# Kernel optimization log

Hardware: AMD Instinct MI355X
Metric: run time of the kernel (lower is better)

Reference implementation:

```python
"""Hybrid chunk-causal streaming-encoder block (1 layer) with two parallel token mixers.

A: HGRN2 gated linear recurrence with state expansion, computed in chunkwise form.
B: DSA-style sparse attention. A lightweight indexer picks k keys per query, those keys
   are gathered, and attention over them carries a T5 relative-position bias.
Each branch carries a SiLU gate path of its own width. Each branch is projected to D_MODEL,
the branches are merged by per-channel sigmoid gates computed from the normalised input,
and one output projection writes into the residual stream. A final RMSNorm follows.

Inputs : x (BATCH, SEQ, D_MODEL) float32 plus parameters (see setup_inputs).
Output : (BATCH, SEQ, D_MODEL).
"""
import math
import jax, jax.numpy as jnp
from jax import lax

D_MODEL = 2048
BATCH = 1
SEQ = 8192
DEPTH = 1

CHUNK = 64
EPS = 1e-6
A_HEADS = 8
A_HEAD_DIM = 128
A_WIDTH = A_HEADS * A_HEAD_DIM
B_HEADS = 8
B_HEAD_DIM = 128
B_WIDTH = B_HEADS * B_HEAD_DIM
Q_RANK = 512
KV_RANK = 256
IDX_HEADS = 16
IDX_DIM = 128
TOPK_MAX = 256
Q_BLOCK = 128
REL_BUCKETS = 32
REL_MAX_DIST = 128

SPLIT_SIZES = (A_WIDTH, A_WIDTH, A_WIDTH, A_WIDTH,
               Q_RANK, KV_RANK, IDX_DIM, IDX_HEADS, B_WIDTH,
               D_MODEL, D_MODEL)
SPLIT_POINTS = tuple(sum(SPLIT_SIZES[:i + 1]) for i in range(len(SPLIT_SIZES) - 1))
IN_WIDTH = sum(SPLIT_SIZES)


F32 = jnp.float32


def rmsnorm(x, w):
    x32 = x.astype(F32)
    y = x32 * lax.rsqrt(jnp.mean(x32 * x32, axis=-1, keepdims=True) + EPS) * w.astype(F32)
    return y.astype(x.dtype)


def layernorm(x, w, b):
    x32 = x.astype(F32)
    mu = jnp.mean(x32, axis=-1, keepdims=True)
    var = jnp.mean(jnp.square(x32 - mu), axis=-1, keepdims=True)
    y = (x32 - mu) * lax.rsqrt(var + EPS) * w.astype(F32) + b.astype(F32)
    return y.astype(x.dtype)


def t5_bucket(rel):
    half = REL_BUCKETS // 2
    max_exact = half // 2
    base = jnp.where(rel > 0, half, 0)
    n = jnp.abs(rel)
    large = max_exact + (jnp.log(jnp.maximum(n, 1).astype(F32) / max_exact)
                         / math.log(REL_MAX_DIST / max_exact) * (half - max_exact)).astype(jnp.int32)
    large = jnp.minimum(large, half - 1)
    return base + jnp.where(n < max_exact, n, large)


def hgrn2_recurrence(q, k, log_f, v):
    b_, s_, h_, dk = q.shape
    dv = v.shape[-1]
    nc = s_ // CHUNK

    def to_chunks(t):
        return jnp.moveaxis(t.reshape(b_, nc, CHUNK, h_, t.shape[-1]), 1, 0)

    causal = jnp.tril(jnp.ones((CHUNK, CHUNK), bool))

    def step(state, inp):
        q_c, k_c, g_c, v_c = inp
        cum = jnp.cumsum(g_c, axis=1)
        inter = jnp.einsum('bthk,bhkv->bthv', q_c * jnp.exp(cum), state)
        diff = cum[:, :, None] - cum[:, None, :]
        decay = jnp.exp(jnp.where(causal[None, :, :, None, None], diff, -jnp.inf))
        scores = jnp.einsum('bthk,bshk,btshk->bhts', q_c, k_c, decay)
        intra = jnp.einsum('bhts,bshv->bthv', scores, v_c)
        last = cum[:, -1]
        new_state = (jnp.exp(last)[..., None] * state
                     + jnp.einsum('bshk,bshv->bhkv', k_c * jnp.exp(last[:, None] - cum), v_c))
        return new_state, inter + intra

    init = jnp.zeros((b_, h_, dk, dv), F32)
    _, out = lax.scan(step, init, (to_chunks(q), to_chunks(k), to_chunks(log_f), to_chunks(v)))
    return jnp.moveaxis(out, 0, 1).reshape(b_, s_, h_, dv)


def hgrn2_branch(a_q, a_f, a_i, a_g, lb, gnorm_w):
    b_, s_, _ = a_q.shape
    shp = (b_, s_, A_HEADS, A_HEAD_DIM)
    q = (jax.nn.silu(a_q.astype(F32)) * A_HEAD_DIM ** -0.5).reshape(shp)
    f = lb + (1.0 - lb) * jax.nn.sigmoid(a_f.astype(F32))
    k = (1.0 - f).reshape(shp)
    log_f = jnp.log(f).reshape(shp)
    v = a_i.astype(F32).reshape(shp)
    o = hgrn2_recurrence(q, k, log_f, v)
    o = rmsnorm(o, gnorm_w).reshape(b_, s_, A_WIDTH)
    return (o * jax.nn.silu(a_g.astype(F32))).astype(a_q.dtype)


def dsa_branch(c_q, c_kv, k_idx_raw, w_idx_raw, b_g, q_norm_w, kv_norm_w, w_uq, w_qidx,
               w_ukv, kidx_norm_w, kidx_norm_b, rel_bias, topk):
    b_, s_, _ = c_q.shape
    nb = s_ // Q_BLOCK
    cq = rmsnorm(c_q, q_norm_w)
    q = (cq @ w_uq).reshape(b_, s_, B_HEADS, B_HEAD_DIM)
    q_idx = (cq @ w_qidx).reshape(b_, s_, IDX_HEADS, IDX_DIM)
    kv = (rmsnorm(c_kv, kv_norm_w) @ w_ukv).reshape(b_, s_, B_HEADS, 2 * B_HEAD_DIM)
    k, v = kv[..., :B_HEAD_DIM], kv[..., B_HEAD_DIM:]
    k_idx = layernorm(k_idx_raw, kidx_norm_w, kidx_norm_b).astype(F32)
    w_idx = w_idx_raw.astype(F32) * (IDX_HEADS ** -0.5 * IDX_DIM ** -0.5)
    key_chunk = jnp.arange(s_) // CHUNK
    bias_table = rel_bias.astype(F32)

    def to_blocks(t):
        return jnp.moveaxis(t.reshape((b_, nb, Q_BLOCK) + t.shape[2:]), 1, 0)

    def attend_block(inp):
        q_blk, qi_blk, wi_blk, t0 = inp
        t_pos = t0 + jnp.arange(Q_BLOCK)
        rel_scores = jax.nn.relu(jnp.einsum('bthd,bsd->bths', qi_blk.astype(F32), k_idx))
        score = jnp.einsum('bths,bth->bts', rel_scores, wi_blk)
        visible = key_chunk[None, :] <= (t_pos // CHUNK)[:, None]
        score = jnp.where(visible[None], score, -jnp.inf)
        top_val, top_idx = lax.top_k(score, topk)
        valid = jnp.isfinite(top_val)
        k_sel = jax.vmap(lambda kk, ii: kk[ii])(k, top_idx)
        v_sel = jax.vmap(lambda vv, ii: vv[ii])(v, top_idx)
        logits = jnp.einsum('bthd,btkhd->bthk', q_blk, k_sel).astype(F32) * B_HEAD_DIM ** -0.5
        bias = jnp.moveaxis(bias_table[t5_bucket(top_idx - t_pos[None, :, None])], -1, 2)
        logits = jnp.where(valid[:, :, None, :], logits + bias, -jnp.inf)
        probs = jax.nn.softmax(logits, axis=-1).astype(v.dtype)
        return jnp.einsum('bthk,btkhd->bthd', probs, v_sel)

    out = lax.map(attend_block, (to_blocks(q), to_blocks(q_idx), to_blocks(w_idx),
                                 jnp.arange(nb, dtype=jnp.int32) * Q_BLOCK))
    out = jnp.moveaxis(out, 0, 1).reshape(b_, s_, B_WIDTH)
    return out * jax.nn.silu(b_g)


def setup_inputs(seed: int = 0) -> dict:
    key = jax.random.key(seed)
    ks = jax.random.split(key, 20)
    nrm = lambda k, shape, scale: jax.random.normal(k, shape, F32) * scale
    return {
        'x': nrm(ks[0], (BATCH, SEQ, D_MODEL), 1.0),
        'norm_w': 1.0 + nrm(ks[1], (DEPTH, D_MODEL), 0.02),
        'w_in': nrm(ks[2], (DEPTH, D_MODEL, IN_WIDTH), D_MODEL ** -0.5),
        'lb_table': nrm(ks[3], (DEPTH + 1, A_WIDTH), 0.1),
        'gnorm_a': 1.0 + nrm(ks[4], (DEPTH, A_HEAD_DIM), 0.02),
        'q_norm_w': 1.0 + nrm(ks[5], (DEPTH, Q_RANK), 0.02),
        'kv_norm_w': 1.0 + nrm(ks[6], (DEPTH, KV_RANK), 0.02),
        'w_uq': nrm(ks[7], (DEPTH, Q_RANK, B_WIDTH), Q_RANK ** -0.5),
        'w_qidx': nrm(ks[8], (DEPTH, Q_RANK, IDX_HEADS * IDX_DIM), Q_RANK ** -0.5),
        'w_ukv': nrm(ks[9], (DEPTH, KV_RANK, 2 * B_WIDTH), KV_RANK ** -0.5),
        'kidx_norm_w': 1.0 + nrm(ks[10], (DEPTH, IDX_DIM), 0.02),
        'kidx_norm_b': nrm(ks[11], (DEPTH, IDX_DIM), 0.02),
        'w_pa': nrm(ks[12], (DEPTH, A_WIDTH, D_MODEL), A_WIDTH ** -0.5),
        'w_pb': nrm(ks[13], (DEPTH, B_WIDTH, D_MODEL), B_WIDTH ** -0.5),
        'w_out': nrm(ks[14], (DEPTH, D_MODEL, D_MODEL), D_MODEL ** -0.5),
        'rel_bias': nrm(ks[15], (REL_BUCKETS, B_HEADS), 0.5),
        'final_norm_w': 1.0 + nrm(ks[16], (D_MODEL,), 0.02),
    }


def reference(x, norm_w, w_in, lb_table, gnorm_a, q_norm_w, kv_norm_w, w_uq, w_qidx, w_ukv,
              kidx_norm_w, kidx_norm_b, w_pa, w_pb, w_out, rel_bias, final_norm_w):
    s_ = x.shape[1]
    topk = min(TOPK_MAX, s_ // 4)
    lb_all = jnp.cumsum(jax.nn.softmax(lb_table.astype(F32), axis=0), axis=0)
    for layer in range(DEPTH):
        h = rmsnorm(x, norm_w[layer])
        proj = h @ w_in[layer]
        (a_q, a_f, a_i, a_g, c_q, c_kv, k_idx_raw, w_idx_raw, b_g, m_a, m_b) = jnp.split(
            proj, SPLIT_POINTS, axis=-1)
        y_a = hgrn2_branch(a_q, a_f, a_i, a_g, lb_all[layer], gnorm_a[layer])
        y_b = dsa_branch(c_q, c_kv, k_idx_raw, w_idx_raw, b_g, q_norm_w[layer], kv_norm_w[layer],
                         w_uq[layer], w_qidx[layer], w_ukv[layer], kidx_norm_w[layer],
                         kidx_norm_b[layer], rel_bias, topk)
        merged = (jax.nn.sigmoid(m_a) * (y_a @ w_pa[layer])
                  + jax.nn.sigmoid(m_b) * (y_b @ w_pb[layer]))
        x = x + merged @ w_out[layer]
    return rmsnorm(x, final_norm_w)
```

## Files before the change

kernel.hip:

```cpp
#include <hip/hip_runtime.h>
#include <cstdio>

#define LAS __attribute__((address_space(3)))
#define GAS __attribute__((address_space(1)))
typedef unsigned short bf16;
typedef short bf16x8 __attribute__((ext_vector_type(8)));
typedef short s16x4 __attribute__((ext_vector_type(4)));
typedef float f32x4 __attribute__((ext_vector_type(4)));
typedef float f32x2 __attribute__((ext_vector_type(2)));
typedef float f32x16 __attribute__((ext_vector_type(16)));
typedef unsigned u32x4 __attribute__((ext_vector_type(4)));
typedef unsigned u32x2 __attribute__((ext_vector_type(2)));

namespace pg8 {
constexpr int BM = 256, BK = 64, HALF = 128, HTB = HALF * BK * 2, STAGE_BYTES = 8 * HTB, NXCD = 8, WGM = 8;
__device__ __forceinline__ int lds_byte(int r, int c) { const int st = (r >> 4) * 2 + (c >> 5), rr = r & 15, cc = c & 31, ob = rr * 64 + cc * 2; return st * 1024 + (ob ^ (((ob >> 9) & 1) << 5)); }
__device__ __forceinline__ void stage_rc(int b, int& R, int& C) { const int st = b / 1024, sb = b % 1024, swz = sb ^ (((sb >> 9) & 1) << 5); R = (st >> 1) * 16 + swz / 64; C = (st & 1) * 32 + (swz % 64) / 2; }
__device__ __forceinline__ int perm32(int rho) { const int n = rho >> 4, i = rho & 15; return 8 * (i >> 2) + 4 * n + (i & 3); }
struct Unit { int pm, pn, sub; };
struct TileOrder {
    int nM, nN, nwg, G, c;
    __device__ void init(int M, int N, int G_, int c_) { nM = M / BM; nN = N / BM; nwg = nM * nN; G = G_; c = c_; }
    __device__ bool tile(int i, int& pm, int& pn) const {
        const long L = (long)i * G + c; if (L >= nwg) return false;
// ... 75 lines not shown
            PG8_LDB(B1, 0, 1); PG8_STAGE(PG8_SB(0, 0), b2, voffB);
            PG8_BAR; PG8_WAIT_L(0); PG8_MMA(0, 1, At, B1); PG8_BAR;
            PG8_LDA(At, 0, 1); PG8_STAGE(PG8_SA(0, 0), a2, voffA);
            PG8_BAR; PG8_WAIT_L(0); PG8_MMA(1, 0, At, B0); PG8_BAR; PG8_SCHED;
            PG8_STAGE(PG8_SB(0, 1), b2 + hstepB, voffB);
            PG8_WAIT_V(6); PG8_BAR; PG8_MMA(1, 1, At, B1); PG8_BAR;
            PG8_LDB(B0, 1, 0); PG8_SCHED; PG8_LDA(At, 1, 0); PG8_STAGE(PG8_SA(0, 1), a2 + hstepA, voffA);
            PG8_WAIT_L(8); PG8_BAR; PG8_WAIT_L(0); PG8_MMA(0, 0, At, B0); PG8_BAR; PG8_SCHED;
            PG8_LDB(B1, 1, 1); PG8_STAGE(PG8_SB(1, 0), b3, voffB);
            PG8_BAR; PG8_WAIT_L(0); PG8_MMA(0, 1, At, B1); PG8_BAR;
            PG8_LDA(At, 1, 1); PG8_STAGE(PG8_SA(1, 0), a3, voffA);
            PG8_BAR; PG8_WAIT_L(0); PG8_MMA(1, 0, At, B0); PG8_BAR; PG8_SCHED;
            PG8_STAGE(PG8_SB(1, 1), b3 + hstepB, voffB);
            PG8_WAIT_V(6); PG8_BAR; PG8_MMA(1, 1, At, B1); PG8_BAR;
            }
        }
        if constexpr (ALIGN_EPI) { if (wr == 0) PG8_BAR; }
        E(acc, cur, wr, wc, fr, fq);
        if (!has_next) break;
        if (!S.keep(cur)) {
#pragma unroll
            for (int a = 0; a < 2; ++a)
#pragma unroll
                for (int b = 0; b < 2; ++b)
#pragma unroll
                    for (int m = 0; m < 4; ++m)
#pragma unroll
                        for (int n = 0; n < 2; ++n) acc[a][b][m][n] = (f32x4){0.f, 0.f, 0.f, 0.f};
        }
        cur = nxt; cA = nA; cB = nB; ++ui;
        if constexpr (ALIGN_EPI) { if (wr == 1) PG8_BAR; }
    }
    PG8_WAIT_V(0);
    if constexpr (!ALIGN_EPI) { if (wr == 0) PG8_BAR; }
    PG8_BAR;
#undef PG8_SA
#undef PG8_SB
#undef PG8_STAGE
#undef PG8_LDA
#undef PG8_LDB
#undef PG8_MMA
#undef PG8_WAIT_V
#undef PG8_WAIT_L
#undef PG8_BAR
#undef PG8_SCHED
}
}

#ifndef PROBE_REP
#define PROBE_REP -1
#endif
#define REP(k) for (int _r = 0; _r < ((k) == PROBE_REP ? 2 : 1); ++_r)
constexpr int S_ = 8192, D_ = 2048, AW = 1024, QR = 512, KVR = 256, IDXD = 128, IDXH = 16, BH = 8, TOPK = 256, CHUNK = 64, NCH = S_ / CHUNK;
constexpr int IN_W = 10128, NIN = 10240;
constexpr float EPS = 1e-6f;
constexpr int NWAVES = 8, NTHR = 512;

constexpr size_t MiB = 1u << 20;
constexpr size_t WS_CTL = 0, CTL_ZERO_BYTES = 1 * MiB;
constexpr size_t WS_LB = 1 * MiB;
constexpr size_t WS_NCNT = 1 * MiB + 64 * 1024;
constexpr size_t WS_DLAST = 1 * MiB + 128 * 1024;
constexpr size_t WS_WIDX = 2 * MiB;
constexpr size_t WS_WQ = 4 * MiB;
constexpr size_t WS_WUV = 8 * MiB;
constexpr size_t WS_WPA = 9 * MiB, WS_WPB = 13 * MiB;
constexpr size_t WS_WOUT = 17 * MiB;
constexpr size_t WS_QA = 25 * MiB;
constexpr size_t WS_G = 41 * MiB;
constexpr size_t WS_VA = 73 * MiB;
constexpr size_t WS_GA = 89 * MiB;
constexpr size_t WS_GB = 105 * MiB;
constexpr size_t WS_SA = 121 * MiB;
constexpr size_t WS_SB = 153 * MiB;
constexpr size_t WS_RAW = 185 * MiB;
constexpr size_t WS_H = 217 * MiB;
constexpr size_t WS_CQN = 217 * MiB, WS_CKVN = 225 * MiB, WS_KIDX = 229 * MiB, WS_IDX = 231 * MiB;
constexpr size_t WS_WIN = 249 * MiB;
constexpr size_t WS_QABS = 249 * MiB;
constexpr size_t WS_SPT = 281 * MiB;
constexpr size_t WS_END = 313 * MiB;
constexpr int RS_WORD = 65536;
constexpr int CW_BAR = 4096;

typedef __bf16 bf16x2_t __attribute__((ext_vector_type(2)));
typedef short s16x2 __attribute__((ext_vector_type(2)));
__device__ __forceinline__ unsigned pk2(float lo, float hi) { const f32x2 v = {lo, hi}; return __builtin_bit_cast(unsigned, __builtin_convertvector(v, bf16x2_t)); }
__device__ __forceinline__ unsigned f2bf(float f) { return pk2(f, 0.f) & 0xffffu; }
__device__ __forceinline__ unsigned pk2_relu(float lo, float hi) { const f32x2 v = {lo, hi}; const s16x2 z = {0, 0};
    return __builtin_bit_cast(unsigned, __builtin_elementwise_max(__builtin_bit_cast(s16x2, __builtin_convertvector(v, bf16x2_t)), z)); }
__device__ __forceinline__ float bf2f(unsigned short b) { return __builtin_bit_cast(float, ((unsigned)b) << 16); }
__device__ __forceinline__ float bflo(unsigned w) { return __builtin_bit_cast(float, w << 16); }
__device__ __forceinline__ float bfhi(unsigned w) { return __builtin_bit_cast(float, w & 0xffff0000u); }
__device__ __forceinline__ float wave_sum(float v) {
#pragma unroll
    for (int o = 1; o < 64; o <<= 1) v += __shfl_xor(v, o);
    return v;
}
__device__ __forceinline__ float sigmoidf_(float x) { return __builtin_amdgcn_rcpf(1.0f + __expf(-x)); }
__device__ __forceinline__ float siluf_(float x) { return x * __builtin_amdgcn_rcpf(1.0f + __expf(-x)); }
#define LDS_WAIT() asm volatile("s_waitcnt lgkmcnt(0)" ::: "memory")
#define VM_WAIT() asm volatile("s_waitcnt vmcnt(0)" ::: "memory")

#define XB_TMO      128
#define XB_XCNT(j)  (256  + 64 * (j))
#define XB_XSUB(j)  (1280 + 64 * (j))
#define XB_XGEN(j)  (2304 + 64 * (j))
#define XB_TOP      3328
#define XB_TOPGEN   3392
#define XCD_BAR_WORDS 3456
#define XB_SPIN_CAP (1u << 22)
__device__ __forceinline__ unsigned xb_ld(unsigned* p)              { return __hip_atomic_load(p, __ATOMIC_RELAXED, __HIP_MEMORY_SCOPE_AGENT); }
__device__ __forceinline__ unsigned xb_add(unsigned* p, unsigned v) { return __hip_atomic_fetch_add(p, v, __ATOMIC_RELAXED, __HIP_MEMORY_SCOPE_AGENT); }
__device__ __forceinline__ unsigned xb_xcc_id() { return (unsigned)__builtin_amdgcn_s_getreg((3 << 11) | 20) & 0xFu; }
#define XB_SPIN(cond, bar) do { unsigned _sp = 0; while (cond) { __builtin_amdgcn_s_sleep(1); \
    if ((++_sp & 255u) == 0u) { if (xb_ld(&(bar)[XB_TMO])) break; if (_sp > XB_SPIN_CAP) { atomicAdd(&(bar)[XB_TMO], 1u); break; } } } } while (0)
struct XcdBarrier { unsigned* bar; unsigned x; volatile LAS unsigned* st; };
__device__ __forceinline__ XcdBarrier xcd_barrier_post(unsigned* bar, volatile LAS unsigned* st) {
    XcdBarrier b; b.bar = bar; b.x = xb_xcc_id(); b.st = st;
    if (threadIdx.x == 0) (void)xb_add(&bar[XB_XCNT(b.x)], 1u);
    return b;
}
__device__ __forceinline__ void xcd_barrier_complete(unsigned* bar, unsigned x, unsigned& nloc, unsigned& nx) {
    const unsigned G = gridDim.x * gridDim.y * gridDim.z;
    unsigned sum, cnt, mine, sp = 0u;
    for (;;) {
        sum = 0u; cnt = 0u; mine = 0u;
#pragma unroll
        for (unsigned j = 0; j < 16; ++j) { const unsigned c = xb_ld(&bar[XB_XCNT(j)]); sum += c; cnt += (c > 0u) ? 1u : 0u; mine = (j == x) ? c : mine; }
        if (sum == G) break;
        __builtin_amdgcn_s_sleep(1);
        if ((++sp & 255u) == 0u) { if (xb_ld(&bar[XB_TMO])) break; if (sp > XB_SPIN_CAP) { atomicAdd(&bar[XB_TMO], 1u); break; } }
    }
    nloc = mine > 0u ? mine : 1u; nx = cnt > 0u ? cnt : 1u;
}
__device__ __forceinline__ void xcd_barrier(const XcdBarrier& b) {
    asm volatile("s_waitcnt vmcnt(0)" ::: "memory");
    __syncthreads();
    if (threadIdx.x == 0) {
        unsigned* bar = b.bar;
        __builtin_amdgcn_s_waitcnt(0);
        unsigned nloc = b.st[0], nx = b.st[1];
        if (nloc == 0u) { xcd_barrier_complete(bar, b.x, nloc, nx); b.st[0] = nloc; b.st[1] = nx; }
        const unsigned old = xb_add(&bar[XB_XSUB(b.x)], 1u);
        const unsigned gen = old / nloc;
        if (old + 1u == (gen + 1u) * nloc) {
            __builtin_amdgcn_fence(__ATOMIC_RELEASE, "agent");
            asm volatile("s_waitcnt vmcnt(0)" ::: "memory");
            const unsigned og = xb_add(&bar[XB_TOP], 1u);
            const unsigned tg = og / nx;
            if (og + 1u == (tg + 1u) * nx) xb_add(&bar[XB_TOPGEN], 1u);
            else XB_SPIN(xb_ld(&bar[XB_TOPGEN]) == tg, bar);
            __builtin_amdgcn_fence(__ATOMIC_ACQUIRE, "agent");
            xb_add(&bar[XB_XGEN(b.x)], 1u);
            asm volatile("s_waitcnt vmcnt(0)" ::: "memory");
        } else {
            XB_SPIN(xb_ld(&bar[XB_XGEN(b.x)]) == gen, bar);
            __builtin_amdgcn_fence(__ATOMIC_ACQUIRE, "agent");
            asm volatile("s_waitcnt vmcnt(0)" ::: "memory");
        }
    }
    __syncthreads();
}

struct Args {
    const float *x, *norm_w, *w_in, *lb_table, *gnorm_a, *q_norm_w, *kv_norm_w, *w_uq, *w_qidx, *w_ukv, *kidx_norm_w, *kidx_norm_b, *w_pa, *w_pb, *w_out, *rel_bias, *final_norm_w;
// ... 298 lines not shown
            f32x4 lg[2] = {{0.f, 0.f, 0.f, 0.f}, {0.f, 0.f, 0.f, 0.f}};
#pragma unroll
            for (int ks = 0; ks < 8; ++ks)
#pragma unroll
                for (int T = 0; T < 2; ++T) { const bf16x8 kf = *(const LAS bf16x8*)(size_t)(aqk[ks & 3] + 256 * (ks >> 2) + 8192 * T);
                    lg[T] = __builtin_amdgcn_mfma_f32_16x16x32_bf16(kf, qf[ks], lg[T], 0, 0, 0); }
            float mx = -INFINITY;
#pragma unroll
            for (int T = 0; T < 2; ++T)
#pragma unroll
                for (int r = 0; r < 4; ++r) { const int j = 32 * ch + 16 * T + 4 * fq + r; float v = lg[T][r] + bv[T][r];
                    v = (j < n) ? v : -INFINITY; lg[T][r] = v; mx = fmaxf(mx, v); }
            mx = fmaxf(mx, __shfl_xor(mx, 16)); mx = fmaxf(mx, __shfl_xor(mx, 32));
            const float m_new = fmaxf(m_run, mx), scale = __expf(m_run - m_new);
            float sm = 0.f;
#pragma unroll
            for (int T = 0; T < 2; ++T)
#pragma unroll
                for (int r = 0; r < 4; ++r) { const float p = __expf(lg[T][r] - m_new); lg[T][r] = p; sm += p; }
            sm += __shfl_xor(sm, 16); sm += __shfl_xor(sm, 32);
            l_run = l_run * scale + sm; m_run = m_new;
            bf16x8 pf; { const unsigned w0 = pk2(lg[0][0], lg[0][1]), w1 = pk2(lg[0][2], lg[0][3]), w2 = pk2(lg[1][0], lg[1][1]), w3 = pk2(lg[1][2], lg[1][3]);
                pf = __builtin_bit_cast(bf16x8, (u32x4){w0, w1, w2, w3}); }
            if (__any(scale != 1.f)) {
#pragma unroll
                for (int ct = 0; ct < 16; ++ct) oa[ct] *= scale; }
#pragma unroll
            for (int ct = 0; ct < 16; ++ct) {
                const s16x4 lo = __builtin_bit_cast(s16x4, __builtin_amdgcn_ds_read_tr16_b64_v4i16((LAS s16x4*)(size_t)(apv[ct & 7] + 256 * (ct >> 3))));
                const s16x4 hi = __builtin_bit_cast(s16x4, __builtin_amdgcn_ds_read_tr16_b64_v4i16((LAS s16x4*)(size_t)(apv[ct & 7] + 256 * (ct >> 3) + 8192)));
                const bf16x8 cf = {lo[0], lo[1], lo[2], lo[3], hi[0], hi[1], hi[2], hi[3]};
                oa[ct] = __builtin_amdgcn_mfma_f32_16x16x32_bf16(cf, pf, oa[ct], 0, 0, 0);
            }
            LDS_WAIT();
        }
        if (fr < BH) { const float inv = __builtin_amdgcn_rcpf(l_run); bf16* o = OL + (size_t)t * 2048 + fr * 256 + 4 * fq;
#pragma unroll
            for (int ct = 0; ct < 16; ++ct) { u32x2 pw; pw.x = pk2(oa[ct][0] * inv, oa[ct][1] * inv); pw.y = pk2(oa[ct][2] * inv, oa[ct][3] * inv); *(u32x2*)(o + 16 * ct) = pw; } }
    }
}

__device__ __forceinline__ unsigned fkey(float f) { const unsigned u = __builtin_bit_cast(unsigned, f); return (u & 0x80000000u) ? ~u : (u | 0x80000000u); }
__device__ __forceinline__ void lds_add_u32(LAS unsigned* p, unsigned v) { asm volatile("ds_add_u32 %0, %1" :: "v"((unsigned)(size_t)p), "v"(v) : "memory"); }
constexpr int IX_KBUF = 65536, IX_CAP = 512;
__device__ __noinline__ void select_slow(const float* sc, int nvis, LAS int* idxrow, LAS unsigned* hist, int lane) {
    unsigned prefix = 0u; int need = TOPK;
#pragma unroll 1
    for (int pass = 0; pass < 4; ++pass) {
        const int shift = 24 - 8 * pass;
#pragma unroll
        for (int j = 0; j < 4; ++j) hist[lane * 4 + j] = 0u;
        LDS_WAIT();
        const unsigned himask = pass == 0 ? 0u : (0xffffffffu << (shift + 8));
        for (int i = lane; i < nvis; i += 64) { const unsigned kk = fkey(sc[i]); if ((kk & himask) == (prefix & himask)) __hip_atomic_fetch_add(&hist[(kk >> shift) & 255u], 1u, __ATOMIC_RELAXED, __HIP_MEMORY_SCOPE_WORKGROUP); }
        LDS_WAIT();
        unsigned cnt[4]; unsigned tl = 0u;
#pragma unroll
        for (int j = 0; j < 4; ++j) { cnt[j] = hist[lane * 4 + j]; tl += cnt[j]; }
        unsigned incl = tl;
#pragma unroll
        for (int o = 1; o < 64; o <<= 1) { const unsigned v = __shfl_down(incl, o); if (lane + o < 64) incl += v; }
        unsigned above = incl - tl;
        int dsel = -1; unsigned asel = 0u;
#pragma unroll
        for (int j = 3; j >= 0; --j) { if (dsel < 0 && above < (unsigned)need && above + cnt[j] >= (unsigned)need) { dsel = lane * 4 + j; asel = above; } above += cnt[j]; }
        const unsigned long long bal = __ballot(dsel >= 0);
        const int src = __ffsll((long long)bal) - 1;
        const int d = __shfl(dsel, src); const unsigned ab = __shfl(asel, src);
        need -= (int)ab; prefix |= ((unsigned)d) << shift;
    }
    int base = 0, eqseen = 0;
    for (int i0 = 0; i0 < nvis; i0 += 64) {
        const int i = i0 + lane; const unsigned kk = fkey(sc[i]);
        const bool gt = kk > prefix, eq = kk == prefix;
        const unsigned long long beq = __ballot(eq);
        const unsigned long long lt_mask = (1ull << lane) - 1ull;
        const int eqrank = eqseen + __popcll(beq & lt_mask);
        const bool sel = gt || (eq && eqrank < need);
        const unsigned long long bs = __ballot(sel);
        if (sel) idxrow[base + __popcll(bs & lt_mask)] = i;
        base += __popcll(bs); eqseen += __popcll(beq);
    }
}
__device__ __forceinline__ void p4_indexer(const Ctx& C, const Args& a, float* SCall) {
    unsigned char* ws = a.ws;
    const bf16* QIDX = (const bf16*)(ws + WS_RAW); const char* KIDXb = (const char*)(ws + WS_KIDX); const float* WIDX = (const float*)(ws + WS_WIDX);
    LAS int* sidx = (LAS int*)(C.lds + AT_SIDX) + C.wave * 256;
    float* SC = SCall + (size_t)C.wg * (8 * 8192);
    LAS unsigned* HIST = (LAS unsigned*)C.lds;
    LAS unsigned char* KBUF = C.lds + IX_KBUF;
    const int tid = C.tid, lane = C.lane, w = C.wave, quad = w & 1, kg = w >> 1, r16 = lane & 15, kq = lane >> 4;
    for (int ti = C.wg; ti < 1024; ti += C.G) {
        const int tile = (ti < 256) ? ti : (ti < 512) ? 767 - ti : (ti < 768) ? ti : 1791 - ti;
        const int q0 = tile * 8, nvis = ((q0 >> 6) + 1) * CHUNK;
        if (nvis <= TOPK) {
            for (int j = lane; j < TOPK; j += 64) sidx[j] = j < nvis ? j : 0;
            LDS_WAIT(); __syncthreads();
            attn_one(C, a, q0 + w, nvis);
            LDS_WAIT(); __syncthreads();
            continue;
        }
        for (int i = tid; i < 8 * 2048; i += NTHR) HIST[i] = 0u;
        bf16x8 af[4][4];
#pragma unroll
        for (int j = 0; j < 4; ++j) {
            const bf16* qp = QIDX + (size_t)(q0 + 4 * quad + j) * 2048 + r16 * 128 + 8 * kq;
#pragma unroll
            for (int ks = 0; ks < 4; ++ks) af[j][ks] = *(const bf16x8*)(qp + 32 * ks);
        }
        u32x4 wA[2][2];
        { const int grp = r16 >> 2, mem = r16 & 3;
          const f32x4 wv = mem < 2 ? *(const f32x4*)(WIDX + (size_t)(q0 + 4 * quad + 2 * (grp & 1) + mem) * IDXH + 4 * kq) : (f32x4){0.f, 0.f, 0.f, 0.f};
          const unsigned w01 = pk2(wv[0], wv[1]), w23 = pk2(wv[2], wv[3]);
#pragma unroll
          for (int p = 0; p < 2; ++p)
#pragma unroll
              for (int T = 0; T < 2; ++T) { const bool on = (grp == 2 * T + p) && mem < 2;
                  wA[p][T] = (u32x4){(on && mem == 0) ? w01 : 0u, (on && mem == 0) ? w23 : 0u, (on && mem == 1) ? w01 : 0u, (on && mem == 1) ? w23 : 0u}; } }
        const int ntile = nvis >> 5, nstep = (ntile + 3) >> 2;
        const unsigned soffA = (unsigned)((16 * quad + (lane >> 4)) * 256 + (((lane & 15) ^ (lane >> 4)) << 4));
#define IX_STAGE(step_, buf_) do { const int kt_ = 4 * (step_) + kg; if (kt_ < ntile) { const char* sb_ = KIDXb + (size_t)kt_ * 8192; unsigned so_ = soffA; asm volatile("" : "+v"(so_));   \
            _Pragma("unroll") for (int i_ = 0; i_ < 4; ++i_) { \
            __builtin_amdgcn_global_load_lds((const unsigned*)(sb_ + ((so_ ^ (unsigned)(64 * i_)) + (unsigned)(1024 * i_))), (LAS unsigned*)(KBUF + (buf_) * 32768 + kg * 8192 + (4 * quad + i_) * 1024), 16, 0, 0); } } } while (0)
        const unsigned flane = (unsigned)((4 * quad + 2 * (kq & 1)) * 8192 + 16 * (kq >> 1) + r16);
        LAS unsigned* const hlane = HIST + (4 * quad + 2 * (kq & 1)) * 2048;
#define IX_FLUSH(yv, kt_) do { if ((kt_) < ntile) { _Pragma("unroll") for (int j = 0; j < 2; ++j) { float* scb_ = SC + (size_t)((kt_) * 32 + j * 8192); scb_[flane] = yv[j]; \
            const unsigned bin = fkey(yv[j]) >> 20; lds_add_u32(hlane + j * 2048 + (bin >> 1), 1u << (16 * (bin & 1u))); } } } while (0)
        IX_STAGE(0, 0);
        VM_WAIT(); LDS_WAIT(); __builtin_amdgcn_s_barrier();
        float yp[2] = {0.f, 0.f};
        for (int step = 0; step < nstep; ++step) {
            if (step > 0) IX_FLUSH(yp, 4 * (step - 1) + kg);
            if (step + 1 < nstep) IX_STAGE(step + 1, (step + 1) & 1);
            const unsigned tb = (unsigned)(size_t)(KBUF + (step & 1) * 32768 + kg * 8192) + (unsigned)(r16 * 256 + ((kq ^ r16) << 4));
            bf16x8 bfr[2][4];
#pragma unroll
            for (int T = 0; T < 2; ++T)
#pragma unroll
                for (int ks = 0; ks < 4; ++ks) bfr[T][ks] = *(const LAS bf16x8*)(size_t)((tb ^ (unsigned)(64 * ks)) + 4096 * T);
            f32x4 acc[4][2];
#pragma unroll
            for (int j = 0; j < 4; ++j)
#pragma unroll
                for (int T = 0; T < 2; ++T) acc[j][T] = (f32x4){0.f, 0.f, 0.f, 0.f};
#pragma unroll
            for (int ks = 0; ks < 4; ++ks)
#pragma unroll
                for (int j = 0; j < 4; ++j)
#pragma unroll
                    for (int T = 0; T < 2; ++T) acc[j][T] = __builtin_amdgcn_mfma_f32_16x16x32_bf16(af[j][ks], bfr[T][ks], acc[j][T], 0, 0, 0);
            f32x4 y = {0.f, 0.f, 0.f, 0.f};
#pragma unroll
            for (int p = 0; p < 2; ++p)
#pragma unroll
                for (int T = 0; T < 2; ++T) { const f32x4 xa = acc[2 * p][T], xb = acc[2 * p + 1][T];
                    const u32x4 fr4 = {pk2_relu(xa.x, xa.y), pk2_relu(xa.z, xa.w), pk2_relu(xb.x, xb.y), pk2_relu(xb.z, xb.w)};
                    y = __builtin_amdgcn_mfma_f32_16x16x32_bf16(__builtin_bit_cast(bf16x8, wA[p][T]), __builtin_bit_cast(bf16x8, fr4), y, 0, 0, 0); }
            yp[0] = y.x; yp[1] = y.y;
            VM_WAIT(); LDS_WAIT(); __builtin_amdgcn_s_barrier();
        }
        IX_FLUSH(yp, 4 * (nstep - 1) + kg);
        VM_WAIT(); LDS_WAIT();
        __builtin_amdgcn_s_barrier();
#undef IX_STAGE
#undef IX_FLUSH
        for (int rep_q = 0; rep_q < (PROBE_REP == 42 ? 2 : 1); ++rep_q)
        {
            const float* sc = SC + (size_t)w * 8192; LAS int* idxrow = sidx; const unsigned long long lt_mask = (1ull << lane) - 1ull;
            LAS unsigned* hq = HIST + w * 2048;
            unsigned tl = 0u;
#pragma unroll 8
            for (int i = 0; i < 32; ++i) { const unsigned v = hq[lane * 32 + ((i + lane) & 31)]; tl += (v & 0xffffu) + (v >> 16); }
            unsigned incl = tl;
#pragma unroll
            for (int o = 1; o < 64; o <<= 1) { const unsigned v = __shfl_down(incl, o); if (lane + o < 64) incl += v; }
            const unsigned above_l = incl - tl;
            const unsigned long long own = __ballot(above_l < (unsigned)TOPK && above_l + tl >= (unsigned)TOPK);
            const int lo = __ffsll((long long)own) - 1;
            const unsigned above_o = __shfl(above_l, lo);
            const unsigned vw = hq[lo * 32 + (lane >> 1)]; const unsigned cb = (lane & 1) ? (vw >> 16) : (vw & 0xffffu);
            unsigned incl2 = cb;
#pragma unroll
            for (int o = 1; o < 64; o <<= 1) { const unsigned v = __shfl_down(incl2, o); if (lane + o < 64) incl2 += v; }
            const unsigned above_b = above_o + incl2 - cb;
            const unsigned long long ownb = __ballot(above_b < (unsigned)TOPK && above_b + cb >= (unsigned)TOPK);
            const int lb = __ffsll((long long)ownb) - 1;
            const int b1 = lo * 64 + lb; const unsigned ab1 = __shfl(above_b, lb), cn1 = __shfl(cb, lb);
            if (cn1 > (unsigned)IX_CAP) { __builtin_amdgcn_fence(__ATOMIC_ACQUIRE, "agent"); VM_WAIT(); select_slow(sc, nvis, idxrow, hq, lane); }
            else {
                LAS unsigned* cand = (LAS unsigned*)KBUF + w * (2 * IX_CAP);
                const auto scrs = __builtin_amdgcn_make_buffer_rsrc((void*)sc, 0, 8192 * 4, 0x00020000);
                const unsigned klo = (unsigned)b1 << 20, khi = klo + (1u << 20);
                int selbase = 0, cbase = 0;
                for (int i0 = 0; i0 < nvis; i0 += 2048) {
                    f32x4 v[8];
#pragma unroll
                    for (int j = 0; j < 8; ++j) v[j] = __builtin_bit_cast(f32x4, __builtin_amdgcn_raw_buffer_load_b128(scrs, (unsigned)(((i0 + j * 256 + 4 * lane) & 8191) * 4), 0, 16));
#pragma unroll
                    for (int j = 0; j < 8; ++j) { const int e0 = i0 + j * 256 + 4 * lane; const bool valid = e0 < nvis;
#pragma unroll
                        for (int e = 0; e < 4; ++e) { const unsigned kk = fkey(v[j][e]);
                            const bool ge = valid && kk >= klo; const bool sel = ge && (b1 < 4095) && kk >= khi, cd = ge && !sel;
                            const unsigned long long bs = __ballot(sel), bc = __ballot(cd);
                            if (sel) idxrow[selbase + __popcll(bs & lt_mask)] = e0 + e;
                            if (cd) { const int pos = cbase + __popcll(bc & lt_mask); cand[2 * pos] = kk; cand[2 * pos + 1] = (unsigned)(e0 + e); }
                            selbase += __popcll(bs); cbase += __popcll(bc); } }
                }
                LDS_WAIT();
                const int nc = (int)cn1; int need = TOPK - (int)ab1;
                LAS unsigned* h2 = hq;
                unsigned prefix = klo;
#pragma unroll 1
                for (int pass = 0; pass < 3; ++pass) {
                    const int shift = pass == 0 ? 12 : pass == 1 ? 4 : 0; const unsigned dmask = pass == 2 ? 15u : 255u; const unsigned himask = 0xffffffffu << (pass == 0 ? 20 : pass == 1 ? 12 : 4);
#pragma unroll
                    for (int j = 0; j < 4; ++j) h2[lane * 4 + j] = 0u;
                    LDS_WAIT();
                    for (int i = lane; i < nc; i += 64) { const unsigned kk = cand[2 * i]; if ((kk & himask) == (prefix & himask)) __hip_atomic_fetch_add(&h2[(kk >> shift) & dmask], 1u, __ATOMIC_RELAXED, __HIP_MEMORY_SCOPE_WORKGROUP); }
                    LDS_WAIT();
                    unsigned cnt[4]; unsigned tl2 = 0u;
#pragma unroll
                    for (int j = 0; j < 4; ++j) { cnt[j] = h2[lane * 4 + j]; tl2 += cnt[j]; }
                    unsigned inc3 = tl2;
#pragma unroll
                    for (int o = 1; o < 64; o <<= 1) { const unsigned v2 = __shfl_down(inc3, o); if (lane + o < 64) inc3 += v2; }
                    unsigned above = inc3 - tl2; int dsel = -1; unsigned asel = 0u;
#pragma unroll
                    for (int j = 3; j >= 0; --j) { if (dsel < 0 && above < (unsigned)need && above + cnt[j] >= (unsigned)need) { dsel = lane * 4 + j; asel = above; } above += cnt[j]; }
                    const unsigned long long bal = __ballot(dsel >= 0); const int src = __ffsll((long long)bal) - 1;
                    const int d = __shfl(dsel, src); const unsigned ab = __shfl(asel, src);
                    need -= (int)ab; prefix |= ((unsigned)d) << shift;
                }
                int eqseen = 0;
                for (int i0 = 0; i0 < nc; i0 += 64) {
                    const int i = i0 + lane; const bool vi = i < nc; const unsigned kk = vi ? cand[2 * i] : 0u;
                    const bool gt = vi && kk > prefix, eq = vi && kk == prefix;
                    const unsigned long long beq = __ballot(eq);
                    const int eqrank = eqseen + __popcll(beq & lt_mask);
                    const bool sel = gt || (eq && eqrank < need);
                    const unsigned long long bs = __ballot(sel);
                    if (sel) idxrow[selbase + __popcll(bs & lt_mask)] = (int)cand[2 * i + 1];
                    selbase += __popcll(bs); eqseen += __popcll(beq);
                }
            }
        }
        VM_WAIT(); LDS_WAIT(); __syncthreads();
        attn_one(C, a, q0 + w, TOPK);
        LDS_WAIT(); __syncthreads();
    }
}

__device__ __forceinline__ void p4_hgrn_out(const Ctx& C, const Args& a, const bool do_store) {
    unsigned char* ws = a.ws;
    const float* G = (const float*)(ws + WS_G); bf16* QA = (bf16*)(ws + WS_QA); const bf16* VA = (const bf16*)(ws + WS_VA); const bf16* GA = (const bf16*)(ws + WS_GA);
    const bf16* SPT = (const bf16*)(ws + WS_SPT);
    LAS unsigned char* QI = C.lds;
    LAS unsigned char* QM = QI + 64 * R128;
    LAS unsigned char* KM = QM + 64 * R128;
    LAS unsigned char* vT = KM + 64 * R128;
    LAS unsigned char* SCb = vT + 128 * R64;
    LAS float* segtot = (LAS float*)(SCb + 64 * R64);
    LAS float* rsp = segtot + 8 * 128;
    const int tid = C.tid, lane = C.lane, w = C.wave, fr = lane & 15, fq = lane >> 4;
    for (int it = C.wg; it < NCH * BH; it += C.G) {
        const int c = it >> 3, h = it & 7;
        bf16x8 sfr[4][4];
        { const bf16* sp0 = SPT + (size_t)it * 16384 + (size_t)(64 * (w & 1) + fr) * 128 + 8 * fq;
#pragma unroll
          for (int ks = 0; ks < 4; ++ks)
#pragma unroll
              for (int ni = 0; ni < 4; ++ni) sfr[ks][ni] = *(const bf16x8*)(sp0 + (size_t)(16 * ni) * 128 + 32 * ks); }
        unsigned short gav[4][4];
#pragma unroll
        for (int r = 0; r < 4; ++r)
#pragma unroll
            for (int ni = 0; ni < 4; ++ni) gav[r][ni] = GA[(size_t)(c * CHUNK + 16 * (w >> 1) + 4 * fq + r) * AW + h * 128 + 64 * (w & 1) + 16 * ni + fr];
        {
            const int k2 = tid & 63, seg = tid >> 6, t0 = c * CHUNK + seg * 8;
            f32x2 g[8], cum[8]; f32x2 run = {0.f, 0.f};
#pragma unroll
            for (int i = 0; i < 8; ++i) { g[i] = *(const f32x2*)(G + (size_t)(t0 + i) * AW + h * 128 + 2 * k2); run += g[i]; cum[i] = run; }
            unsigned qv[8];
#pragma unroll
            for (int i = 0; i < 8; ++i) qv[i] = *(const unsigned*)(QA + (size_t)(t0 + i) * AW + h * 128 + 2 * k2);
            segtot[seg * 128 + 2 * k2] = run.x; segtot[seg * 128 + 2 * k2 + 1] = run.y;
            { const int v = tid & 127, sg = tid >> 7, tv = c * CHUNK + sg * 16; unsigned vp[8];
#pragma unroll
              for (int i = 0; i < 8; ++i) vp[i] = (unsigned)VA[(size_t)(tv + 2 * i) * AW + h * 128 + v] | ((unsigned)VA[(size_t)(tv + 2 * i + 1) * AW + h * 128 + v] << 16);
              *(LAS u32x4*)(vT + v * R64 + sg * 32) = (u32x4){vp[0], vp[1], vp[2], vp[3]}; *(LAS u32x4*)(vT + v * R64 + sg * 32 + 16) = (u32x4){vp[4], vp[5], vp[6], vp[7]}; }
            __syncthreads();
            f32x2 pre = {0.f, 0.f}, cmid = {0.f, 0.f};
#pragma unroll
            for (int s2 = 0; s2 < 8; ++s2) { const f32x2 st = {segtot[s2 * 128 + 2 * k2], segtot[s2 * 128 + 2 * k2 + 1]}; if (s2 < seg) pre += st; if (s2 < 4) cmid += st; }
#pragma unroll
            for (int i = 0; i < 8; ++i) {
                const f32x2 cm = cum[i] + pre; const float q0 = bflo(qv[i]), q1 = bfhi(qv[i]);
                const int row = seg * 8 + i;
                *(LAS unsigned*)(QI + row * R128 + 4 * k2) = pk2(q0 * __expf(cm.x), q1 * __expf(cm.y));
                *(LAS unsigned*)(QM + row * R128 + 4 * k2) = pk2(q0 * __expf(cm.x - cmid.x), q1 * __expf(cm.y - cmid.y));
                *(LAS unsigned*)(KM + row * R128 + 4 * k2) = pk2(-expm1f(g[i].x) * __expf(cmid.x - cm.x), -expm1f(g[i].y) * __expf(cmid.y - cm.y));
            }
        }
        __syncthreads();
        const int tt = w >> 1;
        {
            f32x4 sa[2] = {{0.f, 0.f, 0.f, 0.f}, {0.f, 0.f, 0.f, 0.f}};
#pragma unroll
            for (int ks = 0; ks < 4; ++ks) {
                const bf16x8 qf = *(const LAS bf16x8*)(QM + (16 * tt + fr) * R128 + (32 * ks + 8 * fq) * 2);
#pragma unroll
                for (int si = 0; si < 2; ++si) { const bf16x8 kf = *(const LAS bf16x8*)(KM + (16 * (2 * (w & 1) + si) + fr) * R128 + (32 * ks + 8 * fq) * 2);
                    sa[si] = __builtin_amdgcn_mfma_f32_16x16x32_bf16(qf, kf, sa[si], 0, 0, 0); }
            }
#pragma unroll
            for (int si = 0; si < 2; ++si)
#pragma unroll
                for (int r = 0; r < 4; ++r) { const int t = 16 * tt + 4 * fq + r, s = 16 * (2 * (w & 1) + si) + fr;
                    *(LAS unsigned short*)(SCb + t * R64 + s * 2) = (unsigned short)f2bf(s <= t ? sa[si][r] : 0.f); }
        }
        __syncthreads();
        f32x4 acc[4];
#pragma unroll
        for (int ni = 0; ni < 4; ++ni) acc[ni] = (f32x4){0.f, 0.f, 0.f, 0.f};
        {
#pragma unroll
            for (int ks = 0; ks < 4; ++ks) {
                const bf16x8 qf = *(const LAS bf16x8*)(QI + (16 * tt + fr) * R128 + (32 * ks + 8 * fq) * 2);
#pragma unroll
                for (int ni = 0; ni < 4; ++ni) acc[ni] = __builtin_amdgcn_mfma_f32_16x16x32_bf16(qf, sfr[ks][ni], acc[ni], 0, 0, 0);
            }
#pragma unroll
            for (int ks = 0; ks < 2; ++ks) {
                const bf16x8 pf = *(const LAS bf16x8*)(SCb + (16 * tt + fr) * R64 + (32 * ks + 8 * fq) * 2);
#pragma unroll
                for (int ni = 0; ni < 4; ++ni) { const bf16x8 vf = *(const LAS bf16x8*)(vT + (64 * (w & 1) + 16 * ni + fr) * R64 + (32 * ks + 8 * fq) * 2);
                    acc[ni] = __builtin_amdgcn_mfma_f32_16x16x32_bf16(pf, vf, acc[ni], 0, 0, 0); }
            }
        }
        float ss[4];
#pragma unroll
        for (int r = 0; r < 4; ++r) { float s = 0.f;
#pragma unroll
            for (int ni = 0; ni < 4; ++ni) s += acc[ni][r] * acc[ni][r];
            s += __shfl_xor(s, 1); s += __shfl_xor(s, 2); s += __shfl_xor(s, 4); s += __shfl_xor(s, 8); ss[r] = s; }
        if (fr == 0) {
#pragma unroll
            for (int r = 0; r < 4; ++r) rsp[(16 * tt + 4 * fq + r) * 2 + (w & 1)] = ss[r]; }
        __syncthreads();
#pragma unroll
        for (int r = 0; r < 4; ++r) {
            const int tl = 16 * tt + 4 * fq + r; const float rstd = rsqrtf((rsp[tl * 2] + rsp[tl * 2 + 1]) * (1.f / 128.f) + EPS);
            const size_t rowoff = (size_t)(c * CHUNK + tl) * AW + h * 128;
#pragma unroll
            for (int ni = 0; ni < 4; ++ni) { const int v = 64 * (w & 1) + 16 * ni + fr;
                const unsigned short yv = (unsigned short)f2bf(acc[ni][r] * rstd * a.gnorm_a[v] * bf2f(gav[r][ni])); if (do_store) QA[rowoff + v] = yv; }
        }
        __syncthreads();
    }
}

struct SchedUV {
    pg8::TileOrder T; const char* Ab; const char* Bb;
    __device__ __forceinline__ bool next(int i, pg8::Unit& u) const { u.sub = 0; return T.tile(i, u.pm, u.pn); }
    __device__ __forceinline__ const char* A(const pg8::Unit& u) const { return Ab + ((size_t)u.pm * 256 * 2048 + (size_t)u.pn * 512) * 2; }
    __device__ __forceinline__ const char* B(const pg8::Unit& u) const { return Bb + (size_t)u.pn * 256 * 512 * 2; }
    __device__ __forceinline__ bool keep(const pg8::Unit&) const { return false; }
};
struct EpiUV {
    unsigned char* ws;
    __device__ __forceinline__ void operator()(f32x4 (&acc)[2][2][4][2], const pg8::Unit& u, int wr, int wc, int fr, int fq) const {
        bf16* O = (bf16*)(ws + WS_GB);
        EPI_FOREACH({ const u32x4 gv = *(const u32x4*)(O + (size_t)row * AW + col); u32x4 w;
            w.x = pk2(v0[0] * bflo(gv.x), v0[1] * bfhi(gv.x)); w.y = pk2(v0[2] * bflo(gv.y), v0[3] * bfhi(gv.y)); w.z = pk2(v1[0] * bflo(gv.z), v1[1] * bfhi(gv.z)); w.w = pk2(v1[2] * bflo(gv.w), v1[3] * bfhi(gv.w));
            *(u32x4*)(O + (size_t)row * AW + col) = w; })
    }
};
struct SchedMerge {
    pg8::TileOrder T; const char* Aa; const char* Ab; const char* Ba; const char* Bb;
    __device__ __forceinline__ bool next(int i, pg8::Unit& u) const { u.sub = i & 1; return T.tile(i >> 1, u.pm, u.pn); }
    __device__ __forceinline__ const char* A(const pg8::Unit& u) const { return (u.sub ? Ab : Aa) + (size_t)u.pm * 256 * AW * 2; }
    __device__ __forceinline__ const char* B(const pg8::Unit& u) const { return (u.sub ? Bb : Ba) + (size_t)u.pn * 256 * AW * 2; }
    __device__ __forceinline__ bool keep(const pg8::Unit& u) const { return u.sub == 0; }
};
struct EpiMerge {
    unsigned char* ws;
    __device__ __forceinline__ void operator()(f32x4 (&acc)[2][2][4][2], const pg8::Unit& u, int wr, int wc, int fr, int fq) const {
        const bf16* SA = (const bf16*)(ws + WS_SA); bf16* SB = (bf16*)(ws + WS_SB);
        if (u.sub == 0) {
            EPI_FOREACH({ const u32x4 av = *(const u32x4*)(SA + (size_t)row * D_ + col); const u32x4 bv = *(const u32x4*)(SB + (size_t)row * D_ + col);
                v0[0] *= bflo(av.x) * __builtin_amdgcn_rcpf(bflo(bv.x)); v0[1] *= bfhi(av.x) * __builtin_amdgcn_rcpf(bfhi(bv.x)); v0[2] *= bflo(av.y) * __builtin_amdgcn_rcpf(bflo(bv.y)); v0[3] *= bfhi(av.y) * __builtin_amdgcn_rcpf(bfhi(bv.y));
                v1[0] *= bflo(av.z) * __builtin_amdgcn_rcpf(bflo(bv.z)); v1[1] *= bfhi(av.z) * __builtin_amdgcn_rcpf(bfhi(bv.z)); v1[2] *= bflo(av.w) * __builtin_amdgcn_rcpf(bflo(bv.w)); v1[3] *= bfhi(av.w) * __builtin_amdgcn_rcpf(bfhi(bv.w)); })
        } else {
            EPI_FOREACH({ const u32x4 bv = *(const u32x4*)(SB + (size_t)row * D_ + col); u32x4 w;
                w.x = pk2(v0[0] * bflo(bv.x), v0[1] * bfhi(bv.x)); w.y = pk2(v0[2] * bflo(bv.y), v0[3] * bfhi(bv.y)); w.z = pk2(v1[0] * bflo(bv.z), v1[1] * bfhi(bv.z)); w.w = pk2(v1[2] * bflo(bv.w), v1[3] * bfhi(bv.w));
                *(u32x4*)(SB + (size_t)row * D_ + col) = w; })
        }
    }
};
struct EpiOut {
    const float* x; bf16* ybf; float* RS;
    __device__ __forceinline__ void operator()(f32x4 (&acc)[2][2][4][2], const pg8::Unit& u, int wr, int wc, int fr, int fq) const {
#pragma unroll
        for (int ai = 0; ai < 2; ++ai)
#pragma unroll
            for (int m = 0; m < 4; ++m) { const int row = u.pm * 256 + ai * 128 + wr * 64 + m * 16 + fr; float ss = 0.f;
#pragma unroll
                for (int bj = 0; bj < 2; ++bj) { const int col = u.pn * 256 + bj * 128 + wc * 32 + 8 * fq; const size_t off = (size_t)row * D_ + col;
                    const f32x4 x0 = *(const f32x4*)(x + off), x1 = *(const f32x4*)(x + off + 4); const f32x4 y0 = x0 + acc[ai][bj][m][0], y1 = x1 + acc[ai][bj][m][1];
                    u32x4 pw; pw.x = pk2(y0[0], y0[1]); pw.y = pk2(y0[2], y0[3]); pw.z = pk2(y1[0], y1[1]); pw.w = pk2(y1[2], y1[3]);
                    *(u32x4*)(ybf + off) = pw;
                    ss += (y0[0] * y0[0] + y0[1] * y0[1]) + (y0[2] * y0[2] + y0[3] * y0[3]) + (y1[0] * y1[0] + y1[1] * y1[1]) + (y1[2] * y1[2] + y1[3] * y1[3]); }
                ss += __shfl_xor(ss, 16); ss += __shfl_xor(ss, 32);
                if (fq == 0) atomicAdd(RS + row, ss); }
    }
};
__device__ __forceinline__ void p9_final_norm(const Ctx& C, const Args& a) {
    const float* RS = (const float*)(a.ws + WS_CTL) + RS_WORD; const bf16* YBF = (const bf16*)(a.ws + WS_G);
    const int gw = C.wg * NWAVES + C.wave, NGW = C.G * NWAVES;
    for (int m = gw; m < S_; m += NGW) {
        const float rs = rsqrtf(RS[m] * (1.f / D_) + EPS);
        const u32x4* yr = (const u32x4*)(YBF + (size_t)m * D_) + C.lane; f32x4* orow = (f32x4*)(a.out + (size_t)m * D_); const f32x4* wr = (const f32x4*)a.final_norm_w;
#pragma unroll
        for (int j = 0; j < 4; ++j) { const u32x4 yv = yr[64 * j]; const int c4 = 2 * (C.lane + 64 * j);
            const f32x4 w0 = wr[c4], w1 = wr[c4 + 1];
            f32x4 o0, o1; o0.x = bflo(yv.x) * rs * w0.x; o0.y = bfhi(yv.x) * rs * w0.y; o0.z = bflo(yv.y) * rs * w0.z; o0.w = bfhi(yv.y) * rs * w0.w;
            o1.x = bflo(yv.z) * rs * w1.x; o1.y = bfhi(yv.z) * rs * w1.y; o1.z = bflo(yv.w) * rs * w1.z; o1.w = bfhi(yv.w) * rs * w1.w;
            orow[c4] = o0; orow[c4 + 1] = o1; }
    }
}

#ifndef MK_N_LAUNCHES
#define MK_N_LAUNCHES 1
#endif
constexpr int N_PHASES = 10;
__global__ void __launch_bounds__(NTHR, 2) mega_fwd(Args a) {
    extern __shared__ __attribute__((aligned(16))) unsigned char lds_raw[];
    Ctx C; C.lds = (LAS unsigned char*)lds_raw; C.tid = threadIdx.x; C.lane = C.tid & 63; C.wave = __builtin_amdgcn_readfirstlane(C.tid >> 6); C.wg = blockIdx.x; C.G = gridDim.x;
    volatile LAS unsigned* MISC = (volatile LAS unsigned*)(C.lds + MISC_OFF);
    if (C.tid < 32) MISC[C.tid] = 0u;
    __syncthreads();
    unsigned char* ws = a.ws;
    XcdBarrier bar; bar.bar = (unsigned*)(ws + WS_CTL) + CW_BAR; bar.x = 0; bar.st = nullptr;
    const int lo = a.ph_lo, hi = a.ph_hi;
    if (hi - lo > 1) bar = xcd_barrier_post((unsigned*)(ws + WS_CTL) + CW_BAR, MISC + 8);
#define IN(k) (lo <= (k) && (k) < hi)
#define SEAM(k) do { if (IN(k) && IN((k) + 1)) xcd_barrier(bar); } while (0)
    float* dscr = a.out;
    if (IN(0)) { REP(0) p0_prep(C, a); } SEAM(0);
    if (IN(1)) {
        SchedPlain S; S.T.init(S_, NIN, C.G, C.wg); S.Ab = (const char*)(ws + WS_H); S.Bb = (const char*)(ws + WS_WIN); S.tA = (size_t)256 * D_ * 2; S.tB = (size_t)256 * D_ * 2;
        EpiProj E{ws}; REP(1) pg8::gemm_phase(C.lds, D_, D_, D_, S, E);
    } SEAM(1);
    if (IN(2)) { REP(2) p2_norms(C, a); REP(12) p2_hgrn_states(C, a, dscr); } SEAM(2);
    if (IN(3)) {
        SchedPlain S; S.T.init(S_, 4096, C.G, C.wg); S.Ab = (const char*)(ws + WS_CQN); S.Bb = (const char*)(ws + WS_WQ); S.tA = (size_t)256 * QR * 2; S.tB = (size_t)256 * QR * 2;
        EpiQ E{ws}; REP(3) pg8::gemm_phase(C.lds, QR, QR, QR, S, E);
        REP(13) p3_scan(C, a, dscr);
    } SEAM(3);
    if (IN(4)) { attn_setup(C, a); REP(4) p4_indexer(C, a, dscr); if (PROBE_REP == 14) p4_hgrn_out(C, a, a.ph_hi > 100); p4_hgrn_out(C, a, true); } SEAM(4);
    if (IN(6)) {
        SchedUV S; S.T.init(S_, AW, C.G, C.wg); S.Ab = (const char*)(ws + WS_RAW); S.Bb = (const char*)(ws + WS_WUV);
        EpiUV E{ws}; pg8::gemm_phase(C.lds, 2048, 512, 512, S, E);
    } SEAM(6);
    if (IN(7)) {
        SchedMerge S; S.T.init(S_, D_, C.G, C.wg); S.Aa = (const char*)(ws + WS_QA); S.Ab = (const char*)(ws + WS_GB); S.Ba = (const char*)(ws + WS_WPA); S.Bb = (const char*)(ws + WS_WPB);
        EpiMerge E{ws}; pg8::gemm_phase(C.lds, AW, AW, AW, S, E);
    } SEAM(7);
    if (IN(8)) {
        SchedPlain S; S.T.init(S_, D_, C.G, C.wg); S.Ab = (const char*)(ws + WS_SB); S.Bb = (const char*)(ws + WS_WOUT); S.tA = (size_t)256 * D_ * 2; S.tB = (size_t)256 * D_ * 2;
        EpiOut E{a.x, (bf16*)(ws + WS_G), (float*)(ws + WS_CTL) + RS_WORD}; pg8::gemm_phase(C.lds, D_, D_, D_, S, E);
    } SEAM(8);
    if (IN(9)) { p9_final_norm(C, a); }
#undef IN
#undef SEAM
}

extern "C" void kernel_launch(void* const* d_in, const int* in_sizes, int n_in, void* d_out, int out_size, void* d_ws, size_t ws_size, hipStream_t stream) {
    static int grid = 0;
    if (grid == 0) {
        if (n_in != 17 || in_sizes[0] != S_ * D_ || out_size != S_ * D_ || ws_size < WS_END) {
            fprintf(stderr, "kernel_launch: unexpected shapes / workspace (n_in %d, in0 %d, out %d, ws %zu < %zu); nothing launched\n", n_in, n_in > 0 ? in_sizes[0] : -1, out_size, ws_size, (size_t)WS_END); grid = -1; return; }
        int dev = 0, cus = 0;
        if (hipGetDevice(&dev) != hipSuccess || hipDeviceGetAttribute(&cus, hipDeviceAttributeMultiprocessorCount, dev) != hipSuccess) { grid = -1; return; }
        if (hipFuncSetAttribute((const void*)mega_fwd, hipFuncAttributeMaxDynamicSharedMemorySize, LDS_BYTES) != hipSuccess) { fprintf(stderr, "kernel_launch: hipFuncSetAttribute failed\n"); grid = -1; return; }
        (void)hipGetLastError();
        grid = cus;
    }
    if (grid < 0) return;
    (void)hipMemsetAsync((char*)d_ws + WS_CTL, 0, CTL_ZERO_BYTES, stream);
    Args a{};
    const float** ip = (const float**)&a;
    for (int i = 0; i < 17; ++i) ip[i] = (const float*)d_in[i];
    a.out = (float*)d_out; a.ws = (unsigned char*)d_ws;
    constexpr int NL = MK_N_LAUNCHES;
    for (int li = 0; li < NL; ++li) {
        a.ph_lo = li * N_PHASES / NL; a.ph_hi = (li + 1) * N_PHASES / NL;
        hipLaunchKernelGGL(mega_fwd, dim3(grid), dim3(NTHR), LDS_BYTES, stream, a);
    }
}
```

Baseline: 993.1 us.

## Use a global atomic work queue for indexer and HGRN output tiles

New measurement: 988.2 us. About the same (-0.5%).

```diff
diff --git a/kernel.hip b/kernel.hip
--- a/kernel.hip
+++ b/kernel.hip
@@ -181,6 +181,8 @@
 constexpr size_t WS_END = 313 * MiB;
 constexpr int RS_WORD = 65536;
 constexpr int CW_BAR = 4096;
+constexpr int CW_Q4 = 8192;
+constexpr int MISC_Q4 = 16;
 
 typedef __bf16 bf16x2_t __attribute__((ext_vector_type(2)));
 typedef short s16x2 __attribute__((ext_vector_type(2)));
@@ -645,7 +647,7 @@
         base += __popcll(bs); eqseen += __popcll(beq);
     }
 }
-__device__ __forceinline__ void p4_indexer(const Ctx& C, const Args& a, float* SCall) {
+__device__ __forceinline__ void p4_indexer(const Ctx& C, const Args& a, float* SCall, unsigned* qc, volatile LAS unsigned* MISC, int& cur) {
     unsigned char* ws = a.ws;
     const bf16* QIDX = (const bf16*)(ws + WS_RAW); const char* KIDXb = (const char*)(ws + WS_KIDX); const float* WIDX = (const float*)(ws + WS_WIDX);
     LAS int* sidx = (LAS int*)(C.lds + AT_SIDX) + C.wave * 256;
@@ -653,14 +655,17 @@
     LAS unsigned* HIST = (LAS unsigned*)C.lds;
     LAS unsigned char* KBUF = C.lds + IX_KBUF;
     const int tid = C.tid, lane = C.lane, w = C.wave, quad = w & 1, kg = w >> 1, r16 = lane & 15, kq = lane >> 4;
-    for (int ti = C.wg; ti < 1024; ti += C.G) {
-        const int tile = (ti < 256) ? ti : (ti < 512) ? 767 - ti : (ti < 768) ? ti : 1791 - ti;
+    while (cur < 1024) {
+        const int tile = 1023 - cur;
         const int q0 = tile * 8, nvis = ((q0 >> 6) + 1) * CHUNK;
         if (nvis <= TOPK) {
             for (int j = lane; j < TOPK; j += 64) sidx[j] = j < nvis ? j : 0;
             LDS_WAIT(); __syncthreads();
+            unsigned nxt = 0u; if (tid == 0) nxt = xb_add(qc, 1u);
             attn_one(C, a, q0 + w, nvis);
+            if (tid == 0) MISC[MISC_Q4] = nxt;
             LDS_WAIT(); __syncthreads();
+            cur = __builtin_amdgcn_readfirstlane((int)MISC[MISC_Q4]);
             continue;
         }
         for (int i = tid; i < 8 * 2048; i += NTHR) HIST[i] = 0u;
@@ -808,12 +813,15 @@
             }
         }
         VM_WAIT(); LDS_WAIT(); __syncthreads();
+        unsigned nxt = 0u; if (tid == 0) nxt = xb_add(qc, 1u);
         attn_one(C, a, q0 + w, TOPK);
+        if (tid == 0) MISC[MISC_Q4] = nxt;
         LDS_WAIT(); __syncthreads();
-    }
-}
-
-__device__ __forceinline__ void p4_hgrn_out(const Ctx& C, const Args& a, const bool do_store) {
+        cur = __builtin_amdgcn_readfirstlane((int)MISC[MISC_Q4]);
+    }
+}
+
+__device__ __forceinline__ void p4_hgrn_out(const Ctx& C, const Args& a, unsigned* qc, volatile LAS unsigned* MISC, int& cur) {
     unsigned char* ws = a.ws;
     const float* G = (const float*)(ws + WS_G); bf16* QA = (bf16*)(ws + WS_QA); const bf16* VA = (const bf16*)(ws + WS_VA); const bf16* GA = (const bf16*)(ws + WS_GA);
     const bf16* SPT = (const bf16*)(ws + WS_SPT);
@@ -825,7 +833,9 @@
     LAS float* segtot = (LAS float*)(SCb + 64 * R64);
     LAS float* rsp = segtot + 8 * 128;
     const int tid = C.tid, lane = C.lane, w = C.wave, fr = lane & 15, fq = lane >> 4;
-    for (int it = C.wg; it < NCH * BH; it += C.G) {
+    while (cur < 1024 + NCH * BH) {
+        const int it = cur - 1024;
+        unsigned nxt = 0u; if (tid == 0) nxt = xb_add(qc, 1u);
         const int c = it >> 3, h = it & 7;
         bf16x8 sfr[4][4];
         { const bf16* sp0 = SPT + (size_t)it * 16384 + (size_t)(64 * (w & 1) + fr) * 128 + 8 * fq;
@@ -916,9 +926,11 @@
             const size_t rowoff = (size_t)(c * CHUNK + tl) * AW + h * 128;
 #pragma unroll
             for (int ni = 0; ni < 4; ++ni) { const int v = 64 * (w & 1) + 16 * ni + fr;
-                const unsigned short yv = (unsigned short)f2bf(acc[ni][r] * rstd * a.gnorm_a[v] * bf2f(gav[r][ni])); if (do_store) QA[rowoff + v] = yv; }
-        }
-        __syncthreads();
+                const unsigned short yv = (unsigned short)f2bf(acc[ni][r] * rstd * a.gnorm_a[v] * bf2f(gav[r][ni])); QA[rowoff + v] = yv; }
+        }
+        if (tid == 0) MISC[MISC_Q4] = nxt;
+        LDS_WAIT(); __syncthreads();
+        cur = __builtin_amdgcn_readfirstlane((int)MISC[MISC_Q4]);
     }
 }
 
@@ -1020,7 +1032,13 @@
         EpiQ E{ws}; REP(3) pg8::gemm_phase(C.lds, QR, QR, QR, S, E);
         REP(13) p3_scan(C, a, dscr);
     } SEAM(3);
-    if (IN(4)) { attn_setup(C, a); REP(4) p4_indexer(C, a, dscr); if (PROBE_REP == 14) p4_hgrn_out(C, a, a.ph_hi > 100); p4_hgrn_out(C, a, true); } SEAM(4);
+    if (IN(4)) {
+        unsigned* qc = (unsigned*)(ws + WS_CTL) + CW_Q4;
+        if (C.tid == 0) MISC[MISC_Q4] = xb_add(qc, 1u);
+        attn_setup(C, a);
+        int cur = __builtin_amdgcn_readfirstlane((int)MISC[MISC_Q4]);
+        p4_indexer(C, a, dscr, qc, MISC, cur); p4_hgrn_out(C, a, qc, MISC, cur);
+    } SEAM(4);
     if (IN(6)) {
         SchedUV S; S.T.init(S_, AW, C.G, C.wg); S.Ab = (const char*)(ws + WS_RAW); S.Bb = (const char*)(ws + WS_WUV);
         EpiUV E{ws}; pg8::gemm_phase(C.lds, 2048, 512, 512, S, E);
```
